# Kernel optimization log

Hardware: AMD Instinct MI355X
Metric: run time of the kernel (lower is better)

## Reference

```python
"""Hybrid autoregressive decoder trunk: DEPTH post-norm (DeepNorm) layers.
Each layer has two sub-layers.
1. Gated parallel token-mixing sub-layer. Three branches read the same input through one combined input projection:
   (A) dilated sliding-window causal attention with (window, dilation) head groups (128,1), (512,4) and (2048,16), plus a shared T5 relative-position bias; per-head outputs of the groups are combined weighted by their softmax denominators.
   (B) chunked causal gMLP spatial gating.
   (C) S5 complex-diagonal state-space layer followed by a GLU.
   Each branch output is projected to D_MODEL, the branches are merged by per-channel sigmoid gates computed from the input, and one output projection follows.
2. SwiGLU FFN sub-layer.
Each sub-layer ends with x <- LayerNorm(alpha * x + sublayer(x)).
Input x: (BATCH, SEQ, D_MODEL) float32. Output: (BATCH, SEQ, D_MODEL).
"""
import math
import jax
import jax.numpy as jnp
from jax import lax
import numpy as np

D_MODEL = 2048
BATCH = 8
SEQ = 4096
DEPTH = 4

ATT_PATTERNS = ((128, 1), (512, 4), (2048, 16))
N_GROUPS_A = len(ATT_PATTERNS)
HEADS_PER_GROUP = 8
HEAD_DIM = 64
N_HEADS_A = N_GROUPS_A * HEADS_PER_GROUP
QKV_WIDTH_A = N_HEADS_A * HEAD_DIM
WIDTH_A = HEADS_PER_GROUP * HEAD_DIM
ATT_BLOCK = 128
N_REL_BUCKETS = 32
REL_MAX_DIST = 2048
NEG_INF = -1e30
CHUNK = 128
WIDTH_B = 768
N_GROUPS_B = 6
GROUP_B = WIDTH_B // N_GROUPS_B
WIDTH_C = 768
SSM_GROUP = 16
N_GROUPS_C = WIDTH_C // SSM_GROUP
SSM_STATE = 64
DT_MIN = 1e-3
DT_MAX = 1e-1
N_BRANCH = 3
D_FF = -(-8 * D_MODEL // (3 * 256)) * 256
ALPHA = (2 * DEPTH) ** 0.25
BETA = (8 * DEPTH) ** -0.25
IN_SPLIT = (QKV_WIDTH_A, QKV_WIDTH_A, QKV_WIDTH_A, 2 * WIDTH_B, WIDTH_C, N_BRANCH * D_MODEL)
IN_COLS = sum(IN_SPLIT)


def _layer_norm(x, g, b, eps=1e-5):
    xf = x.astype(jnp.float32)
    mu = jnp.mean(xf, axis=-1, keepdims=True)
    var = jnp.mean(jnp.square(xf - mu), axis=-1, keepdims=True)
    return ((xf - mu) * lax.rsqrt(var + eps) * g + b).astype(x.dtype)


def _t5_bucket(dist):
    max_exact = N_REL_BUCKETS // 2
    d = np.maximum(dist, 1).astype(np.float32)
    scale = (N_REL_BUCKETS - max_exact) / math.log(REL_MAX_DIST / max_exact)
    large = max_exact + (np.log(d / max_exact) * scale).astype(np.int32)
    large = np.minimum(large, N_REL_BUCKETS - 1)
    return np.where(dist < max_exact, dist, large).astype(np.int32)


def _band_steps():
    i = np.arange(ATT_BLOCK)[:, None]
    kk = np.arange(2 * ATT_BLOCK)[None, :]
    return ATT_BLOCK + i - kk


def _group_rel_bias(rel_bias, g, dilation):
    bucket = _t5_bucket(np.maximum(_band_steps(), 0) * dilation)
    cols = rel_bias[:, g * HEADS_PER_GROUP:(g + 1) * HEADS_PER_GROUP]
    return jnp.transpose(cols[bucket], (2, 0, 1)).astype(jnp.float32)


def _dilated_window_attention(q, k, v, bias, dilation, n_steps):
    '''Causal attention of position t over t - dilation*j, j = 0..n_steps.
    q, k, v: (B, S, H, hd). Returns o (B, S, H, hd) float32 and log-denominator (B, S, H).'''
    bsz, s, h, hd = q.shape
    L = s // dilation
    nb = -(-L // ATT_BLOCK)
    lp = nb * ATT_BLOCK

    def to_streams(t):
        t = t.reshape(bsz, L, dilation, h, hd).transpose(0, 2, 1, 3, 4)
        return jnp.pad(t, ((0, 0), (0, 0), (0, lp - L), (0, 0), (0, 0)))

    def to_band(t):
        t = jnp.pad(t, ((0, 0), (0, 0), (ATT_BLOCK, 0), (0, 0), (0, 0)))
        t = t.reshape(bsz, dilation, nb + 1, ATT_BLOCK, h, hd)
        return jnp.concatenate([t[:, :, :-1], t[:, :, 1:]], axis=3)

    qb = to_streams(q).reshape(bsz, dilation, nb, ATT_BLOCK, h, hd)
    kb = to_band(to_streams(k))
    vb = to_band(to_streams(v))
    steps = _band_steps()
    key_idx = (np.arange(nb)[:, None] - 1) * ATT_BLOCK + np.arange(2 * ATT_BLOCK)[None, :]
    mask = ((steps >= 0) & (steps <= n_steps))[None, None] & (key_idx >= 0)[:, None, None, :]
    logits = jnp.einsum('brnqhd,brnkhd->brnhqk', qb, kb, preferred_element_type=jnp.float32)
    logits = jnp.where(mask, logits * (hd ** -0.5) + bias, NEG_INF)
    m = jnp.max(logits, axis=-1, keepdims=True)
    p = jnp.exp(logits - m)
    den = jnp.sum(p, axis=-1, keepdims=True)
    o = jnp.einsum('brnhqk,brnkhd->brnqhd', p, vb.astype(jnp.float32)) / jnp.swapaxes(den, 3, 4)
    lse = jnp.swapaxes((m + jnp.log(den))[..., 0], 3, 4)
    o = o.reshape(bsz, dilation, lp, h, hd)[:, :, :L].transpose(0, 2, 1, 3, 4).reshape(bsz, s, h, hd)
    lse = lse.reshape(bsz, dilation, lp, h)[:, :, :L].transpose(0, 2, 1, 3).reshape(bsz, s, h)
    return o, lse


def _spatial_gating(z, ln_g, ln_b, w_s, b_s):
    '''z: (B, S, 2*WIDTH_B) after GELU. Returns u * (W_s LN(v) + b) within causal 128-chunks.'''
    bsz, s, _ = z.shape
    u, v = jnp.split(z, 2, axis=-1)
    v = _layer_norm(v, ln_g, ln_b)
    vc = v.reshape(bsz, s // CHUNK, CHUNK, N_GROUPS_B, GROUP_B)
    w = jnp.tril(w_s)
    mixed = jnp.einsum('gts,bnsgc->bntgc', w, vc) + jnp.transpose(b_s)[:, :, None]
    return u * mixed.reshape(bsz, s, WIDTH_B)


def _ssm_combine(e1, e2):
    a1r, a1i, b1r, b1i = e1
    a2r, a2i, b2r, b2i = e2
    return (a2r * a1r - a2i * a1i,
            a2r * a1i + a2i * a1r,
            a2r * b1r - a2i * b1i + b2r,
            a2r * b1i + a2i * b1r + b2i)


def _s5(u, lam_re, lam_im, log_dt, b_re, b_im, c_re, c_im, d_skip):
    '''u: (B, S, WIDTH_C). Per group g: x_t = Abar x_{t-1} + Bbar u_t; y_t = Re(C x_t) + D u_t.'''
    bsz, s, _ = u.shape
    f32 = jnp.float32
    uf = u.astype(f32)
    ug = uf.reshape(bsz, s, N_GROUPS_C, SSM_GROUP)
    lr = lam_re.astype(f32)
    li = lam_im.astype(f32)
    dt = jnp.exp(log_dt.astype(f32))[:, None]
    mag = jnp.exp(lr * dt)
    ab_re = mag * jnp.cos(li * dt)
    ab_im = mag * jnp.sin(li * dt)
    nrm = lr * lr + li * li
    cr = ((ab_re - 1.0) * lr + ab_im * li) / nrm
    ci = (ab_im * lr - (ab_re - 1.0) * li) / nrm
    bb_re = cr[..., None] * b_re - ci[..., None] * b_im
    bb_im = cr[..., None] * b_im + ci[..., None] * b_re
    bu_re = jnp.einsum('bsgh,gph->bsgp', ug, bb_re.astype(f32))
    bu_im = jnp.einsum('bsgh,gph->bsgp', ug, bb_im.astype(f32))
    a_re = jnp.broadcast_to(ab_re[None, None], (1, s, N_GROUPS_C, SSM_STATE))
    a_im = jnp.broadcast_to(ab_im[None, None], (1, s, N_GROUPS_C, SSM_STATE))
    _, _, xr, xi = lax.associative_scan(_ssm_combine, (a_re, a_im, bu_re, bu_im), axis=1)
    y = (jnp.einsum('bsgp,ghp->bsgh', xr, c_re.astype(f32))
         - jnp.einsum('bsgp,ghp->bsgh', xi, c_im.astype(f32)))
    return y.reshape(bsz, s, WIDTH_C) + d_skip.astype(f32) * uf


def setup_inputs(seed: int = 0) -> dict:
    key = jax.random.key(seed)
    ks = iter(jax.random.split(key, 32))
    nrm = lambda shape, scale: jax.random.normal(next(ks), shape, jnp.float32) * scale
    gain = lambda shape: 1.0 + nrm(shape, 0.02)
    n_idx = jnp.arange(SSM_STATE, dtype=jnp.float32)
    return {
        'x': nrm((BATCH, SEQ, D_MODEL), 1.0),
        'w_in': nrm((DEPTH, D_MODEL, IN_COLS), D_MODEL ** -0.5),
        'b_in': nrm((DEPTH, IN_COLS), 0.02),
        'rel_bias': nrm((N_REL_BUCKETS, N_HEADS_A), 0.1),
        'sgu_ln_g': gain((DEPTH, WIDTH_B)),
        'sgu_ln_b': nrm((DEPTH, WIDTH_B), 0.02),
        'w_s': nrm((DEPTH, N_GROUPS_B, CHUNK, CHUNK), CHUNK ** -0.5),
        'b_s': gain((DEPTH, N_GROUPS_B, CHUNK)),
        'lam_re': -0.5 + nrm((DEPTH, N_GROUPS_C, SSM_STATE), 0.01),
        'lam_im': math.pi * n_idx + nrm((DEPTH, N_GROUPS_C, SSM_STATE), 0.01),
        'log_dt': jax.random.uniform(next(ks), (DEPTH, N_GROUPS_C), jnp.float32,
                                     minval=math.log(DT_MIN), maxval=math.log(DT_MAX)),
        'b_re': nrm((DEPTH, N_GROUPS_C, SSM_STATE, SSM_GROUP), (2 * SSM_GROUP) ** -0.5),
        'b_im': nrm((DEPTH, N_GROUPS_C, SSM_STATE, SSM_GROUP), (2 * SSM_GROUP) ** -0.5),
        'c_re': nrm((DEPTH, N_GROUPS_C, SSM_GROUP, SSM_STATE), SSM_STATE ** -0.5),
        'c_im': nrm((DEPTH, N_GROUPS_C, SSM_GROUP, SSM_STATE), SSM_STATE ** -0.5),
        'd_skip': nrm((DEPTH, WIDTH_C), 1.0),
        'w_glu': nrm((DEPTH, WIDTH_C, WIDTH_C), WIDTH_C ** -0.5),
        'b_glu': nrm((DEPTH, WIDTH_C), 0.02),
        'w_pa': nrm((DEPTH, WIDTH_A, D_MODEL), WIDTH_A ** -0.5),
        'w_pb': nrm((DEPTH, WIDTH_B, D_MODEL), WIDTH_B ** -0.5),
        'w_pc': nrm((DEPTH, WIDTH_C, D_MODEL), WIDTH_C ** -0.5),
        'w_o': nrm((DEPTH, D_MODEL, D_MODEL), BETA * D_MODEL ** -0.5),
        'ln1_g': gain((DEPTH, D_MODEL)),
        'ln1_b': nrm((DEPTH, D_MODEL), 0.02),
        'w_ffn_in': nrm((DEPTH, D_MODEL, 2 * D_FF), D_MODEL ** -0.5),
        'w_ffn_out': nrm((DEPTH, D_FF, D_MODEL), BETA * D_FF ** -0.5),
        'ln2_g': gain((DEPTH, D_MODEL)),
        'ln2_b': nrm((DEPTH, D_MODEL), 0.02),
    }


def reference(x, w_in, b_in, rel_bias, sgu_ln_g, sgu_ln_b, w_s, b_s, lam_re, lam_im, log_dt,
              b_re, b_im, c_re, c_im, d_skip, w_glu, b_glu, w_pa, w_pb, w_pc, w_o,
              ln1_g, ln1_b, w_ffn_in, w_ffn_out, ln2_g, ln2_b):
    dt = x.dtype
    bsz, s, _ = x.shape
    offs = np.cumsum(IN_SPLIT)[:-1].tolist()
    group_bias = [_group_rel_bias(rel_bias, g, dil) for g, (_, dil) in enumerate(ATT_PATTERNS)]
    for l in range(DEPTH):
        proj = x @ w_in[l] + b_in[l]
        q, k, v, zb, uc, gl = jnp.split(proj, offs, axis=-1)
        q = q.reshape(bsz, s, N_HEADS_A, HEAD_DIM)
        k = k.reshape(bsz, s, N_HEADS_A, HEAD_DIM)
        v = v.reshape(bsz, s, N_HEADS_A, HEAD_DIM)
        outs, lses = [], []
        for g, (window, dil) in enumerate(ATT_PATTERNS):
            sl = slice(g * HEADS_PER_GROUP, (g + 1) * HEADS_PER_GROUP)
            o_g, lse_g = _dilated_window_attention(q[:, :, sl], k[:, :, sl], v[:, :, sl],
                                                   group_bias[g], dil, window // dil)
            outs.append(o_g)
            lses.append(lse_g)
        wts = jax.nn.softmax(jnp.stack(lses, axis=0), axis=0)
        ya = jnp.sum(wts[..., None] * jnp.stack(outs, axis=0), axis=0)
        ya = ya.reshape(bsz, s, WIDTH_A).astype(dt)
        yb = _spatial_gating(jax.nn.gelu(zb), sgu_ln_g[l], sgu_ln_b[l], w_s[l], b_s[l]).astype(dt)
        yc = jax.nn.gelu(_s5(uc, lam_re[l], lam_im[l], log_dt[l], b_re[l], b_im[l],
                             c_re[l], c_im[l], d_skip[l]))
        yc = (yc * jax.nn.sigmoid(yc @ w_glu[l] + b_glu[l])).astype(dt)
        gates = jax.nn.sigmoid(gl.reshape(bsz, s, N_BRANCH, D_MODEL))
        merged = (gates[:, :, 0] * (ya @ w_pa[l]) + gates[:, :, 1] * (yb @ w_pb[l])
                  + gates[:, :, 2] * (yc @ w_pc[l]))
        x = _layer_norm(ALPHA * x + merged @ w_o[l], ln1_g[l], ln1_b[l]).astype(dt)
        gate_f, up = jnp.split(x @ w_ffn_in[l], 2, axis=-1)
        f = (jax.nn.silu(gate_f) * up) @ w_ffn_out[l]
        x = _layer_norm(ALPHA * x + f, ln2_g[l], ln2_b[l]).astype(dt)
    return x
```

## Files before the change

kernel.hip:

```cpp
#include <hip/hip_runtime.h>
#include <cstdio>
#include <cstdint>

#ifndef MK_MULTI
#define MK_MULTI 0
#endif

#define GAS __attribute__((address_space(1)))
#define LAS __attribute__((address_space(3)))
typedef unsigned short bf16_t;
typedef short bf16x8 __attribute__((ext_vector_type(8)));
typedef float f32x4 __attribute__((ext_vector_type(4)));
typedef float f32x2 __attribute__((ext_vector_type(2)));
typedef float f32x16 __attribute__((ext_vector_type(16)));
typedef unsigned u32x4 __attribute__((ext_vector_type(4)));
typedef unsigned u32x2 __attribute__((ext_vector_type(2)));

constexpr int DM = 2048, BATCH = 8, SEQ = 4096, DEPTH = 4, MTOK = BATCH * SEQ;
constexpr int NCOLS_IN = 13056, DFF = 5632;
constexpr float ALPHA = 1.681792830507429f;
constexpr float LN_EPS = 1e-5f;
constexpr float LOG2E = 1.4426950408889634f, LN2 = 0.6931471805599453f;
constexpr int NPH = 14;

__device__ const unsigned char T5B[3][129] = {
 {0,1,2,3,4,5,6,7,8,9,10,11,12,13,14,15,16,16,16,16,16,16,17,17,17,17,17,17,17,17,18,18,18,18,18,18,18,18,18,18,19,19,19,19,19,19,19,19,19,19,19,19,19,19,20,20,20,20,20,20,20,20,20,20,20,20,20,20,20,20,20,20,20,21,21,21,21,21,21,21,21,21,21,21,21,21,21,21,21,21,21,21,21,21,21,21,21,21,21,22,22,22,22,22,22,22,22,22,22,22,22,22,22,22,22,22,22,22,22,22,22,22,22,22,22,22,22,22,22},
 {0,4,8,12,16,16,17,17,18,18,19,19,19,19,20,20,20,20,20,21,21,21,21,21,21,22,22,22,22,22,22,22,22,22,23,23,23,23,23,23,23,23,23,23,23,23,24,24,24,24,24,24,24,24,24,24,24,24,24,24,24,24,25,25,25,25,25,25,25,25,25,25,25,25,25,25,25,25,25,25,25,25,25,26,26,26,26,26,26,26,26,26,26,26,26,26,26,26,26,26,26,26,26,26,26,26,26,26,26,26,26,26,26,27,27,27,27,27,27,27,27,27,27,27,27,27,27,27,27},
 {0,16,18,19,20,21,21,22,22,23,23,23,24,24,24,24,25,25,25,25,25,26,26,26,26,26,26,26,26,27,27,27,27,27,27,27,27,27,27,28,28,28,28,28,28,28,28,28,28,28,28,28,29,29,29,29,29,29,29,29,29,29,29,29,29,29,29,29,29,29,30,30,30,30,30,30,30,30,30,30,30,30,30,30,30,30,30,30,30,30,30,30,30,30,30,31,31,31,31,31,31,31,31,31,31,31,31,31,31,31,31,31,31,31,31,31,31,31,31,31,31,31,31,31,31,31,31,31,31}};

typedef __bf16 bf16x2_t __attribute__((ext_vector_type(2)));
__device__ __forceinline__ unsigned cvt_pk_bf16(float lo, float hi) { const f32x2 v = {lo, hi}; return __builtin_bit_cast(unsigned, __builtin_convertvector(v, bf16x2_t)); }
__device__ __forceinline__ float bf_lo(unsigned w) { return __uint_as_float(w << 16); }
__device__ __forceinline__ float bf_hi(unsigned w) { return __uint_as_float(w & 0xffff0000u); }
__device__ __forceinline__ float fast_sigmoid(float x) { return __builtin_amdgcn_rcpf(1.0f + __builtin_amdgcn_exp2f(-LOG2E * x)); }
__device__ __forceinline__ float gelu_tanh(float x) {
    const float u = x * (1.0f + 0.044715f * x * x);
    return x * __builtin_amdgcn_rcpf(1.0f + __builtin_amdgcn_exp2f(-2.0f * 0.7978845608028654f * LOG2E * u));
}
__device__ __forceinline__ float silu(float x) { return x * fast_sigmoid(x); }
__device__ __forceinline__ void unpack8(const u32x4 w, float (&f)[8]) {
    f[0] = bf_lo(w.x); f[1] = bf_hi(w.x); f[2] = bf_lo(w.y); f[3] = bf_hi(w.y); f[4] = bf_lo(w.z); f[5] = bf_hi(w.z); f[6] = bf_lo(w.w); f[7] = bf_hi(w.w);
}
__device__ __forceinline__ u32x4 pack8(const float (&f)[8]) {
    u32x4 w; w.x = cvt_pk_bf16(f[0], f[1]); w.y = cvt_pk_bf16(f[2], f[3]); w.z = cvt_pk_bf16(f[4], f[5]); w.w = cvt_pk_bf16(f[6], f[7]); return w;
}
__device__ __forceinline__ float shfl_xor_l(float v, int o, int lane) { return __int_as_float(__builtin_amdgcn_ds_bpermute((lane ^ o) << 2, __float_as_int(v))); }
__device__ __forceinline__ float wave_sum(float v, int lane) {
#pragma unroll
    for (int o = 1; o < 64; o <<= 1) v += shfl_xor_l(v, o, lane);
    return v;
}

namespace pg8 {
constexpr int BM = 256, BK = 64, HALF = 128, HTB = HALF * BK * 2, STAGE_BYTES = 8 * HTB, NXCD = 8, WGM = 8;
__host__ __device__ __forceinline__ int lds_byte(int r, int c) { const int st = (r >> 4) * 2 + (c >> 5), rr = r & 15, cc = c & 31, ob = rr * 64 + cc * 2; return st * 1024 + (ob ^ (((ob >> 9) & 1) << 5)); }
__host__ __device__ __forceinline__ void stage_rc(int b, int& R, int& C) { const int st = b / 1024, sb = b % 1024, swz = sb ^ (((sb >> 9) & 1) << 5); R = (st >> 1) * 16 + swz / 64; C = (st & 1) * 32 + (swz % 64) / 2; }
__host__ __device__ __forceinline__ int perm32(int rho) { const int n = rho >> 4, i = rho & 15; return 8 * (i >> 2) + 4 * n + (i & 3); }

struct Unit { int pm, pn, g; };
struct OpDesc { unsigned rs, ks; int cshift; unsigned cstride; };
// ... 480 lines not shown
        for (int p = 0; p < 64; ++p) {
            const float c_r = cre[(g * 16 + hp) * 64 + p], c_i = cim[(g * 16 + hp) * 64 + p];
            const f32x2 pw = PW[(size_t)(g * 64 + p) * 65 + j], bb = BB[(size_t)(g * 64 + p) * 16 + h];
            const float wr_ = c_r * pw.x - c_i * pw.y, wi_ = c_r * pw.y + c_i * pw.x;
            s += wr_ * bb.x - wi_ * bb.y;
        }
        KJ[i] = s;
    }
}
__device__ __forceinline__ void phase_s5mats(const Frame& F, kptr_t kp, int l) {
    unsigned char* ws = KWS(kp);
    const int gt = F.vcu * 512 + F.tid, NGT = F.G * 512;
    const f32x2* PW = (const f32x2*)(ws + WS_TAB + (size_t)l * TAB_LAYER + TAB_PW); const f32x2* BB = (const f32x2*)(ws + WS_TAB + (size_t)l * TAB_LAYER + TAB_BB);
    const float* KJ = (const float*)(ws + WS_MISC + MS_KJ);
    bf16_t* BT = (bf16_t*)(ws + WS_S5BT);
    for (int i = gt; i < 48 * 1152 * 128; i += NGT) {
        const int ch = i & 127, row = (i >> 7) % 1152, g = (i >> 7) / 1152;
        const int k0 = ch * 8, s = k0 >> 4, h0 = k0 & 15;
        float v[8];
        if (row < 1024) {
            const int t = row >> 4, hp = row & 15;
            if (s <= t) { const float* kq = KJ + (((size_t)g * 64 + (t - s)) * 16 + hp) * 16 + h0; const f32x4 k0v = *(const f32x4*)kq, k1v = *(const f32x4*)(kq + 4);
                v[0] = k0v[0]; v[1] = k0v[1]; v[2] = k0v[2]; v[3] = k0v[3]; v[4] = k1v[0]; v[5] = k1v[1]; v[6] = k1v[2]; v[7] = k1v[3]; }
            else {
#pragma unroll
                for (int j = 0; j < 8; ++j) v[j] = 0.f; }
        } else {
            const int r2 = row - 1024, ri = r2 >> 6, p = r2 & 63;
            const f32x2 pw = PW[(size_t)(g * 64 + p) * 65 + (63 - s)];
#pragma unroll
            for (int j = 0; j < 8; ++j) { const f32x2 bb = BB[(size_t)(g * 64 + p) * 16 + h0 + j]; v[j] = ri ? (pw.x * bb.y + pw.y * bb.x) : (pw.x * bb.x - pw.y * bb.y); }
        }
        *(u32x4*)(BT + ((size_t)g * 1152 + row) * 1024 + k0) = pack8(v);
    }
    const float* cre = KIN(kp, I_CRE) + (size_t)l * 48 * 16 * 64; const float* cim = KIN(kp, I_CIM) + (size_t)l * 48 * 16 * 64;
    bf16_t* QM = (bf16_t*)(ws + WS_S5QM);
    for (int i = gt; i < 48 * 1024 * 32; i += NGT) {
        const int ch = i & 31, row = (i >> 5) & 1023, g = i >> 15;
        const int t = row >> 4, hp = row & 15, k0 = ch * 8;
        float v[8];
        if (k0 < 128) {
            const int ri = k0 >> 6, p0 = k0 & 63;
#pragma unroll
            for (int j = 0; j < 8; ++j) { const int p = p0 + j; const float c_r = cre[(g * 16 + hp) * 64 + p], c_i = cim[(g * 16 + hp) * 64 + p]; const f32x2 pw = PW[(size_t)(g * 64 + p) * 65 + t + 1];
                v[j] = ri ? -(c_r * pw.y + c_i * pw.x) : (c_r * pw.x - c_i * pw.y); }
        } else {
#pragma unroll
            for (int j = 0; j < 8; ++j) v[j] = 0.f;
        }
        *(u32x4*)(QM + ((size_t)g * 1024 + row) * 256 + k0) = pack8(v);
    }
}

__device__ __forceinline__ void attn_wave(const Frame& F, unsigned char* ws, int g, int b, int h, int blk, const LAS float* tab) {
    const int lane = F.lane, q = lane & 31, hh = lane >> 5;
    const int dil = (g == 0) ? 1 : (g == 1 ? 4 : 16), Ls = SEQ / dil, nblk = Ls / 32;
    const int c = blk / nblk, m0 = (blk % nblk) * 32;
    const int gh = g * 8 + h;
    bf16_t* Qb = (bf16_t*)(ws + WS_Q); const bf16_t* Kb = (const bf16_t*)(ws + WS_K); const bf16_t* VT = (const bf16_t*)(ws + WS_VT);
    const size_t tq = (size_t)b * SEQ + (size_t)(m0 + q) * dil + c;
    bf16_t* qrow = Qb + tq * 1536 + gh * 64;
    bf16x8 qf[4];
#pragma unroll
    for (int s = 0; s < 4; ++s) qf[s] = *(const bf16x8*)(qrow + s * 16 + hh * 8);
    const int jmin = (m0 < 128) ? (128 - m0) / 32 : 0;
    f32x16 sc[5];
    const LAS float* tb = tab + gh * 192;
    float mx = -3.0e38f;
#pragma unroll
    for (int j = 0; j < 5; ++j) {
        if (j >= jmin) {
            const int mk = m0 - 128 + 32 * j + q;
            const bf16_t* krow = Kb + ((size_t)b * SEQ + (size_t)mk * dil + c) * 1536 + gh * 64;
            f32x16 acc;
#pragma unroll
            for (int i = 0; i < 16; ++i) acc[i] = 0.f;
#pragma unroll
            for (int s = 0; s < 4; ++s) { const bf16x8 kf = *(const bf16x8*)(krow + s * 16 + hh * 8); acc = __builtin_amdgcn_mfma_f32_32x32x16_bf16(kf, qf[s], acc, 0, 0, 0); }
#pragma unroll
            for (int i = 0; i < 16; ++i) { const int ki = (i & 3) + 8 * (i >> 2) + 4 * hh; const float v = acc[i] + tb[159 + q - 32 * j - ki]; acc[i] = v; mx = fmaxf(mx, v); }
            sc[j] = acc;
        }
    }
    mx = fmaxf(mx, shfl_xor_l(mx, 32, lane));
    float den = 0.f;
    f32x16 o0, o1;
#pragma unroll
    for (int i = 0; i < 16; ++i) { o0[i] = 0.f; o1[i] = 0.f; }
#pragma unroll
    for (int j = 0; j < 5; ++j) {
        if (j >= jmin) {
            float p[16];
#pragma unroll
            for (int i = 0; i < 16; ++i) { p[i] = __builtin_amdgcn_exp2f(sc[j][i] - mx); den += p[i]; }
            const size_t vcol = (size_t)b * SEQ + (size_t)c * Ls + (m0 - 128 + 32 * j);
#pragma unroll
            for (int s = 0; s < 2; ++s) {
                union { bf16x8 v; unsigned w[4]; } pf;
#pragma unroll
                for (int e = 0; e < 4; ++e) pf.w[e] = cvt_pk_bf16(p[8 * s + 2 * e], p[8 * s + 2 * e + 1]);
#pragma unroll
                for (int d = 0; d < 2; ++d) {
                    const bf16_t* vrow = VT + (size_t)(gh * 64 + d * 32 + q) * MTOK + vcol + 16 * s + 4 * hh;
                    union { bf16x8 v; u32x2 h2[2]; } vf;
                    vf.h2[0] = *(const u32x2*)vrow; vf.h2[1] = *(const u32x2*)(vrow + 8);
                    if (d == 0) o0 = __builtin_amdgcn_mfma_f32_32x32x16_bf16(vf.v, pf.v, o0, 0, 0, 0);
                    else        o1 = __builtin_amdgcn_mfma_f32_32x32x16_bf16(vf.v, pf.v, o1, 0, 0, 0);
                }
            }
        }
    }
    den += shfl_xor_l(den, 32, lane);
    const float rden = 1.0f / den;
#pragma unroll
    for (int d = 0; d < 2; ++d)
#pragma unroll
        for (int gq = 0; gq < 4; ++gq) { const f32x16& o = d ? o1 : o0; u32x2 w; w.x = cvt_pk_bf16(o[4 * gq] * rden, o[4 * gq + 1] * rden); w.y = cvt_pk_bf16(o[4 * gq + 2] * rden, o[4 * gq + 3] * rden);
            *(u32x2*)(qrow + d * 32 + 8 * gq + 4 * hh) = w; }
    if (hh == 0) ((float*)(ws + WS_LSE))[tq * 24 + gh] = (mx + __builtin_amdgcn_logf(den)) * LN2;
}
__device__ __forceinline__ void phase_attention(const Frame& F, kptr_t kp) {
    unsigned char* ws = KWS(kp);
    LAS float* tab = (LAS float*)(F.lds + RING_OFF);
    const float* rel = KIN(kp, I_REL);
    for (int i = F.tid; i < 24 * 192; i += 512) { const int gh = i / 192, idx = i % 192, steps = idx - 31, g = gh >> 3;
        tab[i] = (steps >= 0 && steps <= 128) ? rel[(int)T5B[g][steps] * 24 + gh] * LOG2E : -1.0e30f; }
    __syncthreads();
    for (int u = F.vcu; u < 3072; u += F.G) {
        const int g = u >> 10, r = u & 1023, b = r >> 7, r2 = r & 127, h = r2 >> 4, blk = (r2 & 15) * 8 + F.wave;
        attn_wave(F, ws, g, b, h, blk, tab);
    }
    __syncthreads();
}

__device__ __forceinline__ void phase_gmlp(const Frame& F, kptr_t kp, int l) {
    unsigned char* ws = KWS(kp);
    LAS float* part = (LAS float*)(F.lds + RING_OFF);
    LAS f32x2* stat = (LAS f32x2*)(F.lds + RING_OFF + 4096);
    const bf16_t* VGT = (const bf16_t*)(ws + WS_VGT); const bf16_t* U = (const bf16_t*)(ws + WS_U); bf16_t* YB = (bf16_t*)(ws + WS_YB);
    const bf16_t* WT = (const bf16_t*)(ws + WS_MISC + MS_WTRIL);
    const float* lng = KIN(kp, I_SLNG) + l * 768; const float* lnb = KIN(kp, I_SLNB) + l * 768; const float* bs = KIN(kp, I_BS) + l * 768;
    const int lane = F.lane, q = lane & 31, hh = lane >> 5;
    for (int ck = F.vcu; ck < MTOK / 128; ck += F.G) {
        const size_t tok0 = (size_t)ck * 128;
        { const int tt = F.tid & 127, pt = F.tid >> 7; float s = 0.f, s2 = 0.f;
          for (int ch = pt * 192; ch < pt * 192 + 192; ++ch) { const float v = __uint_as_float((unsigned)VGT[(size_t)ch * MTOK + tok0 + tt] << 16); s += v; s2 += v * v; }
          part[(pt * 128 + tt) * 2] = s; part[(pt * 128 + tt) * 2 + 1] = s2; }
        __syncthreads();
        if (F.tid < 128) { float s = 0.f, s2 = 0.f;
#pragma unroll
            for (int pt = 0; pt < 4; ++pt) { s += part[(pt * 128 + F.tid) * 2]; s2 += part[(pt * 128 + F.tid) * 2 + 1]; }
            const float mean = s * (1.0f / 768.0f), var = fmaxf(s2 * (1.0f / 768.0f) - mean * mean, 0.f);
            stat[F.tid] = (f32x2){mean, 1.0f / sqrtf(var + LN_EPS)}; }
        __syncthreads();
        const int ct = F.wave & 3, tta = (F.wave >> 2) ? 1 : 0, ttb = (F.wave >> 2) ? 2 : 3;
        for (int g = 0; g < 6; ++g) {
            const int cch = g * 128 + ct * 32 + q;
            const float gg = lng[cch], gb = lnb[cch];
            const bf16_t* vrow = VGT + (size_t)cch * MTOK + tok0;
            const bf16_t* wa = WT + ((size_t)g * 128 + tta * 32 + q) * 128; const bf16_t* wb = WT + ((size_t)g * 128 + ttb * 32 + q) * 128;
            f32x16 ca, cb;
#pragma unroll
            for (int i = 0; i < 16; ++i) { ca[i] = 0.f; cb[i] = 0.f; }
            for (int ks = 0; ks < 2 * ttb + 2; ++ks) {
                const int s0 = 16 * ks + 8 * hh;
                float vv[8]; unpack8(*(const u32x4*)(vrow + s0), vv);
#pragma unroll
                for (int j = 0; j < 8; ++j) { const f32x2 st = stat[s0 + j]; vv[j] = (vv[j] - st.x) * st.y * gg + gb; }
                union { bf16x8 v; u32x4 w; } af; af.w = pack8(vv);
                const bf16x8 bfb = *(const bf16x8*)(wb + s0);
                cb = __builtin_amdgcn_mfma_f32_32x32x16_bf16(af.v, bfb, cb, 0, 0, 0);
                if (ks < 2 * tta + 2) { const bf16x8 bfa = *(const bf16x8*)(wa + s0); ca = __builtin_amdgcn_mfma_f32_32x32x16_bf16(af.v, bfa, ca, 0, 0, 0); }
            }
#pragma unroll
            for (int w2 = 0; w2 < 2; ++w2) {
                const int tt = w2 ? ttb : tta; const f32x16& cc = w2 ? cb : ca;
                const int t = tt * 32 + q; const float bsv = bs[g * 128 + t];
                const size_t rowoff = (tok0 + t) * 768 + g * 128 + ct * 32 + 4 * hh;
#pragma unroll
                for (int gq = 0; gq < 4; ++gq) { const u32x2 uw = *(const u32x2*)(U + rowoff + 8 * gq);
                    u32x2 w; w.x = cvt_pk_bf16(bf_lo(uw.x) * (cc[4 * gq] + bsv), bf_hi(uw.x) * (cc[4 * gq + 1] + bsv)); w.y = cvt_pk_bf16(bf_lo(uw.y) * (cc[4 * gq + 2] + bsv), bf_hi(uw.y) * (cc[4 * gq + 3] + bsv));
                    *(u32x2*)(YB + rowoff + 8 * gq) = w; }
            }
        }
        __syncthreads();
    }
}

__device__ __forceinline__ void phase_carry_combine(const Frame& F, kptr_t kp, int l) {
    unsigned char* ws = KWS(kp);
    const int gt = F.vcu * 512 + F.tid, NGT = F.G * 512;
    const f32x2* PW = (const f32x2*)(ws + WS_TAB + (size_t)l * TAB_LAYER + TAB_PW);
    const float* E = (const float*)(ws + WS_E); bf16_t* XIN = (bf16_t*)(ws + WS_XIN);
    for (int i = gt; i < BATCH * 48 * 64; i += NGT) {
        const int p = i & 63, g = (i >> 6) % 48, b = (i >> 6) / 48;
        const f32x2 aT = PW[(size_t)(g * 64 + p) * 65 + 64];
        float xr = 0.f, xi = 0.f;
        for (int c = 0; c < 64; ++c) {
            const int n = b * 64 + c;
            bf16_t* xo = XIN + ((size_t)g * 512 + n) * 256;
            xo[p] = (bf16_t)(cvt_pk_bf16(xr, 0.f) & 0xffffu); xo[64 + p] = (bf16_t)(cvt_pk_bf16(xi, 0.f) & 0xffffu); xo[128 + p] = 0; xo[192 + p] = 0;
            const float er = E[((size_t)n * 48 + g) * 128 + p], ei = E[((size_t)n * 48 + g) * 128 + 64 + p];
            const float nr = aT.x * xr - aT.y * xi + er, ni = aT.x * xi + aT.y * xr + ei; xr = nr; xi = ni;
        }
    }
    const bf16_t* O = (const bf16_t*)(ws + WS_Q); const float* LSE = (const float*)(ws + WS_LSE); bf16_t* YA = (bf16_t*)(ws + WS_YA);
    for (size_t i = gt; i < (size_t)MTOK * 64; i += NGT) {
        const size_t tok = i >> 6; const int h = (int)(i >> 3) & 7, ch = (int)i & 7;
        const float l0 = LSE[tok * 24 + h], l1 = LSE[tok * 24 + 8 + h], l2 = LSE[tok * 24 + 16 + h];
        const float mx = fmaxf(l0, fmaxf(l1, l2));
        float w0 = __builtin_amdgcn_exp2f((l0 - mx) * LOG2E), w1 = __builtin_amdgcn_exp2f((l1 - mx) * LOG2E), w2 = __builtin_amdgcn_exp2f((l2 - mx) * LOG2E);
        const float rs = 1.0f / (w0 + w1 + w2); w0 *= rs; w1 *= rs; w2 *= rs;
        float o0[8], o1[8], o2[8];
        unpack8(*(const u32x4*)(O + tok * 1536 + h * 64 + ch * 8), o0); unpack8(*(const u32x4*)(O + tok * 1536 + 512 + h * 64 + ch * 8), o1); unpack8(*(const u32x4*)(O + tok * 1536 + 1024 + h * 64 + ch * 8), o2);
#pragma unroll
        for (int j = 0; j < 8; ++j) o0[j] = w0 * o0[j] + w1 * o1[j] + w2 * o2[j];
        *(u32x4*)(YA + tok * 512 + h * 64 + ch * 8) = pack8(o0);
    }
}

__device__ __forceinline__ void phase_ln(const Frame& F, kptr_t kp, const float* gam, const float* bet, bool write_bf16) {
    const int gw = F.vcu * NWAVES + F.wave, NGW = F.G * NWAVES;
    bf16_t* XB = (bf16_t*)(KWS(kp) + WS_XB);
    for (int r = gw; r < MTOK; r += NGW) {
        f32x4* xr = (f32x4*)(KOUT(kp) + (size_t)r * DM) + F.lane;
        f32x4 v[8]; float s = 0.f;
#pragma unroll
        for (int j = 0; j < 8; ++j) { v[j] = xr[64 * j]; s += (v[j][0] + v[j][1]) + (v[j][2] + v[j][3]); }
        const float mean = wave_sum(s, F.lane) * (1.0f / DM); float s2 = 0.f;
#pragma unroll
        for (int j = 0; j < 8; ++j) { v[j] = v[j] - mean; s2 += (v[j][0] * v[j][0] + v[j][1] * v[j][1]) + (v[j][2] * v[j][2] + v[j][3] * v[j][3]); }
        const float rstd = 1.0f / sqrtf(wave_sum(s2, F.lane) * (1.0f / DM) + LN_EPS);
        u32x2* ob = (u32x2*)(XB + (size_t)r * DM) + F.lane;
#pragma unroll
        for (int j = 0; j < 8; ++j) { const f32x4 gg = *((const f32x4*)gam + F.lane + 64 * j), bb = *((const f32x4*)bet + F.lane + 64 * j);
            const f32x4 o = v[j] * rstd * gg + bb; xr[64 * j] = o;
            if (write_bf16) { u32x2 w; w.x = cvt_pk_bf16(o[0], o[1]); w.y = cvt_pk_bf16(o[2], o[3]); ob[64 * j] = w; } }
    }
}

__global__ void __launch_bounds__(NWAVES * 64, 2) mk_fwd(Args args) {
    extern __shared__ __attribute__((aligned(16))) unsigned char lds_raw[];
    LAS unsigned char* const lds = (LAS unsigned char*)lds_raw;
    int wave_s = __builtin_amdgcn_readfirstlane((int)threadIdx.x >> 6); asm volatile("" : "+s"(wave_s));
    for (int u = threadIdx.x; u < (LDS_BYTES - LDSCTL_OFF) / 4; u += NWAVES * 64) ((LAS unsigned*)(lds + LDSCTL_OFF))[u] = 0u;
    __syncthreads();
#if MK_MULTI
#define GRID_BAR() do {} while (0)
#else
    (void)xcd_barrier_post((unsigned*)(args.ws + WS_CTL) + CW_BAR, (volatile LAS unsigned*)(lds + MISC_OFF) + 8);
#define GRID_BAR() do { PH_REFRESH(); unsigned* bp_ = (unsigned*)(ws + WS_CTL) + CW_BAR; asm volatile("" : "+s"(bp_)); XcdBarrier b_; b_.bar = bp_; b_.x = xb_xcc_id(); b_.st = (volatile LAS unsigned*)(lds + MISC_OFF) + 8; xcd_barrier(b_, F.tid == 0); } while (0)
#endif
    const int lo = args.ph_lo, hi = args.ph_hi;
#define IN(k) (lo <= (k) && (k) < hi)
#define SEAM(k) do { if (IN((k) + 1)) GRID_BAR(); } while (0)
    LAS unsigned char* const ring = lds + RING_OFF;

#define PH_BEGIN() kptr_t kp = (kptr_t)__builtin_amdgcn_kernarg_segment_ptr(); asm volatile("" : "+s"(kp)); unsigned char* ws = KWS(kp); \
        int bx = (int)blockIdx.x; asm volatile("" : "+s"(bx)); unsigned wz_ = (unsigned)wave_s << 6; asm volatile("" : "+s"(wz_)); int tid_ = (int)__builtin_amdgcn_mbcnt_hi(~0u, __builtin_amdgcn_mbcnt_lo(~0u, wz_)); int G_ = (int)gridDim.x; asm volatile("" : "+s"(G_)); \
        Frame F; F.lds = lds; F.tid = tid_; F.lane = tid_ & 63; F.wave = wave_s; F.G = G_; F.vcu = (G_ % 8 == 0) ? (bx % 8) * (G_ / 8) + bx / 8 : bx;
#define PH_REFRESH() do { unsigned wz2_ = (unsigned)wave_s << 6; asm volatile("" : "+s"(wz2_)); F.tid = (int)__builtin_amdgcn_mbcnt_hi(~0u, __builtin_amdgcn_mbcnt_lo(~0u, wz2_)); F.lane = F.tid & 63; } while (0)
    if (IN(0)) { PH_BEGIN(); phase_tables(F, kp); SEAM(0); }
    for (int l = 0; l < DEPTH; ++l) {
        const int pb = 1 + l * NPH;
        if (IN(pb + 0)) { PH_BEGIN(); phase_convert(F, kp, l); SEAM(pb + 0); }
        if (IN(pb + 1)) { PH_BEGIN(); phase_kj(F, kp, l); SEAM(pb + 1); }
        if (IN(pb + 2)) { PH_BEGIN(); phase_s5mats(F, kp, l); SEAM(pb + 2); }
        if (IN(pb + 3)) { PH_BEGIN();
            const float* biasr = (const float*)(ws + WS_MISC + MS_BIASR);
            { pg8::DenseSched S; S.init(ws + WS_XB, ws + WS_WIN, MTOK, 10752, DM, F.G, bx);
              EpiInProj E{(bf16_t*)(ws + WS_Q), (bf16_t*)(ws + WS_K), (bf16_t*)(ws + WS_U), (bf16_t*)(ws + WS_UC), (bf16_t*)(ws + WS_GATES), biasr};
              pg8::gemm_phase(F.tid, ring, DM, pg8::dense_op(DM), pg8::dense_op(DM), S, E); }
            PH_REFRESH();
            { pg8::SwapSched S; S.nM = 5; S.nwg = 5 * 128; S.G = F.G; S.c = bx; S.dil = 1; S.W = (const char*)(ws + WS_WIN) + (size_t)10752 * DM * 2; S.X = (const char*)(ws + WS_XB);
              EpiSwap E{(bf16_t*)(ws + WS_VT), (bf16_t*)(ws + WS_VGT), biasr + 10752, 2};
              pg8::OpDesc dB = pg8::dense_op(DM);
              pg8::gemm_phase(F.tid, ring, DM, pg8::dense_op(DM), dB, S, E); }
            PH_REFRESH();
            { pg8::SwapSched S; S.nM = 2; S.nwg = 2 * 128; S.G = F.G; S.c = bx; S.dil = 4; S.W = (const char*)(ws + WS_WIN) + (size_t)12032 * DM * 2; S.X = (const char*)(ws + WS_XB);
              EpiSwap E{(bf16_t*)(ws + WS_VT) + (size_t)512 * MTOK, (bf16_t*)(ws + WS_VGT), biasr + 12032, 2};
              pg8::OpDesc dB = pg8::dense_op(DM); dB.rs = 4u * DM * 2u;
              pg8::gemm_phase(F.tid, ring, DM, pg8::dense_op(DM), dB, S, E); }
            PH_REFRESH();
            { pg8::SwapSched S; S.nM = 2; S.nwg = 2 * 128; S.G = F.G; S.c = bx; S.dil = 16; S.W = (const char*)(ws + WS_WIN) + (size_t)12544 * DM * 2; S.X = (const char*)(ws + WS_XB);
              EpiSwap E{(bf16_t*)(ws + WS_VT) + (size_t)1024 * MTOK, (bf16_t*)(ws + WS_VGT), biasr + 12544, 2};
              pg8::OpDesc dB = pg8::dense_op(DM); dB.rs = 16u * DM * 2u;
              pg8::gemm_phase(F.tid, ring, DM, pg8::dense_op(DM), dB, S, E); }
            SEAM(pb + 3);
        }
        if (IN(pb + 4)) { PH_BEGIN();
            { pg8::GroupSched S; S.nM = 2; S.nN = 5; S.nwg = 480; S.G = F.G; S.c = bx;
              S.A = (const char*)(ws + WS_UC); S.gA = 32; S.tA = (size_t)256 * 49152 * 2;
              S.B = (const char*)(ws + WS_S5BT); S.gB = (size_t)1152 * 1024 * 2; S.tB = (size_t)256 * 1024 * 2;
              pg8::OpDesc dA; dA.rs = 49152u * 2u; dA.ks = 4u * 768u * 2u; dA.cshift = 4; dA.cstride = 768u * 2u;
              EpiS5A E{(bf16_t*)(ws + WS_YI), (float*)(ws + WS_E)};
              pg8::gemm_phase(F.tid, ring, 1024, dA, pg8::dense_op(1024), S, E); }
            PH_REFRESH();
            phase_gmlp(F, kp, l);
            phase_attention(F, kp);
            SEAM(pb + 4);
        }
        if (IN(pb + 5)) { PH_BEGIN(); phase_carry_combine(F, kp, l); SEAM(pb + 5); }
        if (IN(pb + 6)) { PH_BEGIN();
            pg8::GroupSched S; S.nM = 2; S.nN = 4; S.nwg = 384; S.G = F.G; S.c = bx;
            S.A = (const char*)(ws + WS_XIN); S.gA = (size_t)512 * 256 * 2; S.tA = (size_t)256 * 256 * 2;
            S.B = (const char*)(ws + WS_S5QM); S.gB = (size_t)1024 * 256 * 2; S.tB = (size_t)256 * 256 * 2;
            EpiS5B E{(const bf16_t*)(ws + WS_YI), (const bf16_t*)(ws + WS_UC), KIN(kp, I_DSK) + l * 768, (bf16_t*)(ws + WS_YC)};
            pg8::gemm_phase(F.tid, ring, 256, pg8::dense_op(256), pg8::dense_op(256), S, E);
            SEAM(pb + 6);
        }
        if (IN(pb + 7)) { PH_BEGIN();
            pg8::DenseSched S; S.init(ws + WS_YC, ws + WS_WGLU, MTOK, 768, 768, F.G, bx);
            EpiGlu E{(const bf16_t*)(ws + WS_YC), KIN(kp, I_BGLU) + l * 768, (bf16_t*)(ws + WS_YC2)};
            pg8::gemm_phase(F.tid, ring, 768, pg8::dense_op(768), pg8::dense_op(768), S, E);
            SEAM(pb + 7);
        }
        if (IN(pb + 8)) { PH_BEGIN();
            { pg8::DenseSched S; S.init(ws + WS_YA, ws + WS_WPA, MTOK, DM, 512, F.G, bx);
              EpiMerge<false> E{(const bf16_t*)(ws + WS_GATES), (bf16_t*)(ws + WS_MERGED)};
              pg8::gemm_phase(F.tid, ring, 512, pg8::dense_op(512), pg8::dense_op(512), S, E); }
            PH_REFRESH();
            { pg8::DenseSched S; S.init(ws + WS_YB, ws + WS_WPB, MTOK, DM, 768, F.G, bx);
              EpiMerge<true> E{(const bf16_t*)(ws + WS_GATES) + 2048, (bf16_t*)(ws + WS_MERGED)};
              pg8::gemm_phase(F.tid, ring, 768, pg8::dense_op(768), pg8::dense_op(768), S, E); }
            PH_REFRESH();
            { pg8::DenseSched S; S.init(ws + WS_YC2, ws + WS_WPC, MTOK, DM, 768, F.G, bx);
              EpiMerge<true> E{(const bf16_t*)(ws + WS_GATES) + 4096, (bf16_t*)(ws + WS_MERGED)};
              pg8::gemm_phase(F.tid, ring, 768, pg8::dense_op(768), pg8::dense_op(768), S, E); }
            SEAM(pb + 8);
        }
        if (IN(pb + 9)) { PH_BEGIN();
            pg8::DenseSched S; S.init(ws + WS_MERGED, ws + WS_WO, MTOK, DM, DM, F.G, bx);
            EpiResid E{(l == 0) ? KIN(kp, I_X) : (const float*)KOUT(kp), KOUT(kp)};
            pg8::gemm_phase(F.tid, ring, DM, pg8::dense_op(DM), pg8::dense_op(DM), S, E);
            SEAM(pb + 9);
        }
        if (IN(pb + 10)) { PH_BEGIN(); phase_ln(F, kp, KIN(kp, I_LN1G) + l * DM, KIN(kp, I_LN1B) + l * DM, true); SEAM(pb + 10); }
        if (IN(pb + 11)) { PH_BEGIN();
            pg8::DenseSched S; S.init(ws + WS_XB, ws + WS_WFF1, MTOK, 2 * DFF, DM, F.G, bx);
            EpiSwiglu E{(bf16_t*)(ws + WS_H)};
            pg8::gemm_phase(F.tid, ring, DM, pg8::dense_op(DM), pg8::dense_op(DM), S, E);
            SEAM(pb + 11);
        }
        if (IN(pb + 12)) { PH_BEGIN();
            pg8::DenseSched S; S.init(ws + WS_H, ws + WS_WFF2, MTOK, DM, DFF, F.G, bx);
            EpiResid E{(const float*)KOUT(kp), KOUT(kp)};
            pg8::gemm_phase(F.tid, ring, DFF, pg8::dense_op(DFF), pg8::dense_op(DFF), S, E);
            SEAM(pb + 12);
        }
        if (IN(pb + 13)) { PH_BEGIN(); phase_ln(F, kp, KIN(kp, I_LN2G) + l * DM, KIN(kp, I_LN2B) + l * DM, l + 1 < DEPTH); SEAM(pb + 13); }
    }
#undef IN
#undef SEAM
}

// ... 26 lines not shown
```

Baseline: 20.22 ms.

## Stage attention K/V tiles in LDS per workgroup and vectorize gMLP stats

The attention phase now loads a shared 384-row K tile and a 64-dim V tile for each 256-query block into LDS cooperatively, so the eight waves reuse overlapping window keys instead of each wave re-reading them from global memory. Causal-edge blocks are handled by additive masking rather than skipping. The gMLP layernorm statistics pass now uses 16-byte vector loads split across 32 partitions, and the gating MFMA loop is fully unrolled to a fixed 8 steps, removing the triangular early exit. A compile-time repeat macro is added for timing probes but is inactive by default. The change adds per-block barriers and performs extra MFMAs on masked tiles.

```diff
diff --git a/kernel.hip b/kernel.hip
--- a/kernel.hip
+++ b/kernel.hip
@@ -6,6 +6,10 @@
 #define MK_MULTI 0
 #endif
 
+#ifndef MK_REPEAT
+#define MK_REPEAT (-1)
+#endif
+#define REP(tag) for (int rep_ = 0; rep_ < ((MK_REPEAT) == (tag) ? 2 : 1); ++rep_)
 #define GAS __attribute__((address_space(1)))
 #define LAS __attribute__((address_space(3)))
 typedef unsigned short bf16_t;
@@ -592,104 +596,118 @@
     }
 }
 
-__device__ __forceinline__ void attn_wave(const Frame& F, unsigned char* ws, int g, int b, int h, int blk, const LAS float* tab) {
-    const int lane = F.lane, q = lane & 31, hh = lane >> 5;
-    const int dil = (g == 0) ? 1 : (g == 1 ? 4 : 16), Ls = SEQ / dil, nblk = Ls / 32;
-    const int c = blk / nblk, m0 = (blk % nblk) * 32;
-    const int gh = g * 8 + h;
+constexpr int ATT_KROW = 144, ATT_VROW = 776;
+constexpr int ATT_K_OFF = 0, ATT_V_OFF = 384 * ATT_KROW, ATT_TAB_OFF = ATT_V_OFF + 64 * ATT_VROW;
+static_assert(ATT_TAB_OFF + 24 * 192 * 4 <= RING_BYTES, "attention LDS map");
+__device__ __forceinline__ void phase_attention(const Frame& F, kptr_t kp, const bool dry) {
+    unsigned char* ws = KWS(kp);
+    LAS unsigned char* lk = F.lds + RING_OFF + ATT_K_OFF; LAS unsigned char* lv = F.lds + RING_OFF + ATT_V_OFF;
+    LAS float* tab = (LAS float*)(F.lds + RING_OFF + ATT_TAB_OFF);
+    const float* rel = KIN(kp, I_REL);
+    for (int i = F.tid; i < 24 * 192; i += 512) { const int gh = i / 192, idx = i % 192, steps = idx - 31, g = gh >> 3;
+        tab[i] = (steps >= 0 && steps <= 128) ? rel[(int)T5B[g][steps] * 24 + gh] * LOG2E : -1.0e30f; }
     bf16_t* Qb = (bf16_t*)(ws + WS_Q); const bf16_t* Kb = (const bf16_t*)(ws + WS_K); const bf16_t* VT = (const bf16_t*)(ws + WS_VT);
-    const size_t tq = (size_t)b * SEQ + (size_t)(m0 + q) * dil + c;
-    bf16_t* qrow = Qb + tq * 1536 + gh * 64;
-    bf16x8 qf[4];
-#pragma unroll
-    for (int s = 0; s < 4; ++s) qf[s] = *(const bf16x8*)(qrow + s * 16 + hh * 8);
-    const int jmin = (m0 < 128) ? (128 - m0) / 32 : 0;
-    f32x16 sc[5];
-    const LAS float* tb = tab + gh * 192;
-    float mx = -3.0e38f;
-#pragma unroll
-    for (int j = 0; j < 5; ++j) {
-        if (j >= jmin) {
-            const int mk = m0 - 128 + 32 * j + q;
-            const bf16_t* krow = Kb + ((size_t)b * SEQ + (size_t)mk * dil + c) * 1536 + gh * 64;
+    const int lane = F.lane, q = lane & 31, hh = lane >> 5, w = F.wave;
+    for (int u = F.vcu; u < 3072; u += F.G) {
+        const int g = u >> 10, r = u & 1023, b = r >> 7, r2 = r & 127, h = r2 >> 4, blk8 = r2 & 15;
+        const int dil = (g == 0) ? 1 : (g == 1 ? 4 : 16), Ls = SEQ / dil, nb8 = Ls / 256;
+        const int c = blk8 / nb8, M0 = (blk8 % nb8) * 256, gh = g * 8 + h;
+        const size_t tq = (size_t)b * SEQ + (size_t)(M0 + 32 * w + q) * dil + c;
+        bf16_t* qrow = Qb + tq * 1536 + gh * 64;
+        bf16x8 qf[4];
+#pragma unroll
+        for (int s = 0; s < 4; ++s) qf[s] = *(const bf16x8*)(qrow + s * 16 + hh * 8);
+        { u32x4 kr[6], vr[6];
+#pragma unroll
+          for (int i = 0; i < 6; ++i) { const int idx = F.tid + 512 * i, row = idx >> 3, ch = idx & 7; int pos = M0 - 128 + row; pos = pos < 0 ? 0 : pos;
+              kr[i] = *(const u32x4*)(Kb + ((size_t)b * SEQ + (size_t)pos * dil + c) * 1536 + gh * 64 + ch * 8); }
+#pragma unroll
+          for (int i = 0; i < 6; ++i) { const int idx = F.tid + 512 * i, dim = idx / 48, ch = idx % 48; int pos = M0 - 128 + ch * 8; pos = pos < 0 ? 0 : pos;
+              vr[i] = *(const u32x4*)(VT + (size_t)(gh * 64 + dim) * MTOK + (size_t)b * SEQ + (size_t)c * Ls + pos); }
+#pragma unroll
+          for (int i = 0; i < 6; ++i) { const int idx = F.tid + 512 * i, row = idx >> 3, ch = idx & 7; *(LAS u32x4*)(lk + row * ATT_KROW + ch * 16) = kr[i]; }
+#pragma unroll
+          for (int i = 0; i < 6; ++i) { const int idx = F.tid + 512 * i, dim = idx / 48, ch = idx % 48; LAS unsigned char* d = lv + dim * ATT_VROW + ch * 16;
+              *(LAS u32x2*)d = (u32x2){vr[i].x, vr[i].y}; *(LAS u32x2*)(d + 8) = (u32x2){vr[i].z, vr[i].w}; } }
+        __syncthreads();
+        const int jmin = (M0 == 0 && w < 4) ? 4 - w : 0;
+        const LAS float* tb = tab + gh * 192;
+        f32x16 sc[5];
+        float mx = -3.0e38f;
+#pragma unroll
+        for (int j = 0; j < 5; ++j) {
+            const LAS unsigned char* krow = lk + (32 * w + 32 * j + q) * ATT_KROW + hh * 16;
             f32x16 acc;
 #pragma unroll
             for (int i = 0; i < 16; ++i) acc[i] = 0.f;
 #pragma unroll
-            for (int s = 0; s < 4; ++s) { const bf16x8 kf = *(const bf16x8*)(krow + s * 16 + hh * 8); acc = __builtin_amdgcn_mfma_f32_32x32x16_bf16(kf, qf[s], acc, 0, 0, 0); }
-#pragma unroll
-            for (int i = 0; i < 16; ++i) { const int ki = (i & 3) + 8 * (i >> 2) + 4 * hh; const float v = acc[i] + tb[159 + q - 32 * j - ki]; acc[i] = v; mx = fmaxf(mx, v); }
+            for (int s = 0; s < 4; ++s) { const bf16x8 kf = *(const LAS bf16x8*)(krow + s * 32); acc = __builtin_amdgcn_mfma_f32_32x32x16_bf16(kf, qf[s], acc, 0, 0, 0); }
+            const float tmask = (j < jmin) ? -1.0e30f : 0.f;
+#pragma unroll
+            for (int i = 0; i < 16; ++i) { const int ki = (i & 3) + 8 * (i >> 2) + 4 * hh; const float v = acc[i] + tb[159 + q - 32 * j - ki] + tmask; acc[i] = v; mx = fmaxf(mx, v); }
             sc[j] = acc;
         }
-    }
-    mx = fmaxf(mx, shfl_xor_l(mx, 32, lane));
-    float den = 0.f;
-    f32x16 o0, o1;
-#pragma unroll
-    for (int i = 0; i < 16; ++i) { o0[i] = 0.f; o1[i] = 0.f; }
-#pragma unroll
-    for (int j = 0; j < 5; ++j) {
-        if (j >= jmin) {
+        mx = fmaxf(mx, shfl_xor_l(mx, 32, lane));
+        float den = 0.f;
+        f32x16 o0, o1;
+#pragma unroll
+        for (int i = 0; i < 16; ++i) { o0[i] = 0.f; o1[i] = 0.f; }
+#pragma unroll
+        for (int j = 0; j < 5; ++j) {
             float p[16];
 #pragma unroll
             for (int i = 0; i < 16; ++i) { p[i] = __builtin_amdgcn_exp2f(sc[j][i] - mx); den += p[i]; }
-            const size_t vcol = (size_t)b * SEQ + (size_t)c * Ls + (m0 - 128 + 32 * j);
 #pragma unroll
             for (int s = 0; s < 2; ++s) {
-                union { bf16x8 v; unsigned w[4]; } pf;
-#pragma unroll
-                for (int e = 0; e < 4; ++e) pf.w[e] = cvt_pk_bf16(p[8 * s + 2 * e], p[8 * s + 2 * e + 1]);
+                union { bf16x8 v; unsigned w4[4]; } pf;
+#pragma unroll
+                for (int e = 0; e < 4; ++e) pf.w4[e] = cvt_pk_bf16(p[8 * s + 2 * e], p[8 * s + 2 * e + 1]);
 #pragma unroll
                 for (int d = 0; d < 2; ++d) {
-                    const bf16_t* vrow = VT + (size_t)(gh * 64 + d * 32 + q) * MTOK + vcol + 16 * s + 4 * hh;
+                    const LAS unsigned char* vrow = lv + (d * 32 + q) * ATT_VROW + (32 * w + 32 * j + 16 * s + 4 * hh) * 2;
                     union { bf16x8 v; u32x2 h2[2]; } vf;
-                    vf.h2[0] = *(const u32x2*)vrow; vf.h2[1] = *(const u32x2*)(vrow + 8);
+                    vf.h2[0] = *(const LAS u32x2*)vrow; vf.h2[1] = *(const LAS u32x2*)(vrow + 16);
                     if (d == 0) o0 = __builtin_amdgcn_mfma_f32_32x32x16_bf16(vf.v, pf.v, o0, 0, 0, 0);
                     else        o1 = __builtin_amdgcn_mfma_f32_32x32x16_bf16(vf.v, pf.v, o1, 0, 0, 0);
                 }
             }
         }
-    }
-    den += shfl_xor_l(den, 32, lane);
-    const float rden = 1.0f / den;
-#pragma unroll
-    for (int d = 0; d < 2; ++d)
-#pragma unroll
-        for (int gq = 0; gq < 4; ++gq) { const f32x16& o = d ? o1 : o0; u32x2 w; w.x = cvt_pk_bf16(o[4 * gq] * rden, o[4 * gq + 1] * rden); w.y = cvt_pk_bf16(o[4 * gq + 2] * rden, o[4 * gq + 3] * rden);
-            *(u32x2*)(qrow + d * 32 + 8 * gq + 4 * hh) = w; }
-    if (hh == 0) ((float*)(ws + WS_LSE))[tq * 24 + gh] = (mx + __builtin_amdgcn_logf(den)) * LN2;
-}
-__device__ __forceinline__ void phase_attention(const Frame& F, kptr_t kp) {
-    unsigned char* ws = KWS(kp);
-    LAS float* tab = (LAS float*)(F.lds + RING_OFF);
-    const float* rel = KIN(kp, I_REL);
-    for (int i = F.tid; i < 24 * 192; i += 512) { const int gh = i / 192, idx = i % 192, steps = idx - 31, g = gh >> 3;
-        tab[i] = (steps >= 0 && steps <= 128) ? rel[(int)T5B[g][steps] * 24 + gh] * LOG2E : -1.0e30f; }
-    __syncthreads();
-    for (int u = F.vcu; u < 3072; u += F.G) {
-        const int g = u >> 10, r = u & 1023, b = r >> 7, r2 = r & 127, h = r2 >> 4, blk = (r2 & 15) * 8 + F.wave;
-        attn_wave(F, ws, g, b, h, blk, tab);
-    }
-    __syncthreads();
+        den += shfl_xor_l(den, 32, lane);
+        const float rden = 1.0f / den;
+        bf16_t* orow = dry ? (bf16_t*)(ws + WS_YC) + tq * 1536 + gh * 64 : qrow;
+#pragma unroll
+        for (int d = 0; d < 2; ++d)
+#pragma unroll
+            for (int gq = 0; gq < 4; ++gq) { const f32x16& o = d ? o1 : o0; u32x2 wv; wv.x = cvt_pk_bf16(o[4 * gq] * rden, o[4 * gq + 1] * rden); wv.y = cvt_pk_bf16(o[4 * gq + 2] * rden, o[4 * gq + 3] * rden);
+                *(u32x2*)(orow + d * 32 + 8 * gq + 4 * hh) = wv; }
+        if (hh == 0 && !dry) ((float*)(ws + WS_LSE))[tq * 24 + gh] = (mx + __builtin_amdgcn_logf(den)) * LN2;
+        __syncthreads();
+    }
 }
 
 __device__ __forceinline__ void phase_gmlp(const Frame& F, kptr_t kp, int l) {
     unsigned char* ws = KWS(kp);
     LAS float* part = (LAS float*)(F.lds + RING_OFF);
-    LAS f32x2* stat = (LAS f32x2*)(F.lds + RING_OFF + 4096);
+    LAS f32x2* stat = (LAS f32x2*)(F.lds + RING_OFF + 32768);
     const bf16_t* VGT = (const bf16_t*)(ws + WS_VGT); const bf16_t* U = (const bf16_t*)(ws + WS_U); bf16_t* YB = (bf16_t*)(ws + WS_YB);
     const bf16_t* WT = (const bf16_t*)(ws + WS_MISC + MS_WTRIL);
     const float* lng = KIN(kp, I_SLNG) + l * 768; const float* lnb = KIN(kp, I_SLNB) + l * 768; const float* bs = KIN(kp, I_BS) + l * 768;
     const int lane = F.lane, q = lane & 31, hh = lane >> 5;
     for (int ck = F.vcu; ck < MTOK / 128; ck += F.G) {
         const size_t tok0 = (size_t)ck * 128;
-        { const int tt = F.tid & 127, pt = F.tid >> 7; float s = 0.f, s2 = 0.f;
-          for (int ch = pt * 192; ch < pt * 192 + 192; ++ch) { const float v = __uint_as_float((unsigned)VGT[(size_t)ch * MTOK + tok0 + tt] << 16); s += v; s2 += v * v; }
-          part[(pt * 128 + tt) * 2] = s; part[(pt * 128 + tt) * 2 + 1] = s2; }
+        { const int t8 = (F.tid & 15) * 8, pt = F.tid >> 4; float sm[8], sq[8];
+#pragma unroll
+          for (int j = 0; j < 8; ++j) { sm[j] = 0.f; sq[j] = 0.f; }
+#pragma unroll 6
+          for (int i = 0; i < 24; ++i) { float v[8]; unpack8(*(const u32x4*)(VGT + (size_t)(pt * 24 + i) * MTOK + tok0 + t8), v);
+#pragma unroll
+              for (int j = 0; j < 8; ++j) { sm[j] += v[j]; sq[j] += v[j] * v[j]; } }
+#pragma unroll
+          for (int j = 0; j < 8; ++j) { part[(pt * 128 + t8 + j) * 2] = sm[j]; part[(pt * 128 + t8 + j) * 2 + 1] = sq[j]; } }
         __syncthreads();
         if (F.tid < 128) { float s = 0.f, s2 = 0.f;
-#pragma unroll
-            for (int pt = 0; pt < 4; ++pt) { s += part[(pt * 128 + F.tid) * 2]; s2 += part[(pt * 128 + F.tid) * 2 + 1]; }
+#pragma unroll 8
+            for (int pt = 0; pt < 32; ++pt) { s += part[(pt * 128 + F.tid) * 2]; s2 += part[(pt * 128 + F.tid) * 2 + 1]; }
             const float mean = s * (1.0f / 768.0f), var = fmaxf(s2 * (1.0f / 768.0f) - mean * mean, 0.f);
             stat[F.tid] = (f32x2){mean, 1.0f / sqrtf(var + LN_EPS)}; }
         __syncthreads();
@@ -702,15 +720,16 @@
             f32x16 ca, cb;
 #pragma unroll
             for (int i = 0; i < 16; ++i) { ca[i] = 0.f; cb[i] = 0.f; }
-            for (int ks = 0; ks < 2 * ttb + 2; ++ks) {
+#pragma unroll
+            for (int ks = 0; ks < 8; ++ks) {
                 const int s0 = 16 * ks + 8 * hh;
                 float vv[8]; unpack8(*(const u32x4*)(vrow + s0), vv);
 #pragma unroll
                 for (int j = 0; j < 8; ++j) { const f32x2 st = stat[s0 + j]; vv[j] = (vv[j] - st.x) * st.y * gg + gb; }
                 union { bf16x8 v; u32x4 w; } af; af.w = pack8(vv);
-                const bf16x8 bfb = *(const bf16x8*)(wb + s0);
+                const bf16x8 bfb = *(const bf16x8*)(wb + s0), bfa = *(const bf16x8*)(wa + s0);
                 cb = __builtin_amdgcn_mfma_f32_32x32x16_bf16(af.v, bfb, cb, 0, 0, 0);
-                if (ks < 2 * tta + 2) { const bf16x8 bfa = *(const bf16x8*)(wa + s0); ca = __builtin_amdgcn_mfma_f32_32x32x16_bf16(af.v, bfa, ca, 0, 0, 0); }
+                ca = __builtin_amdgcn_mfma_f32_32x32x16_bf16(af.v, bfa, ca, 0, 0, 0);
             }
 #pragma unroll
             for (int w2 = 0; w2 < 2; ++w2) {
@@ -803,10 +822,10 @@
     if (IN(0)) { PH_BEGIN(); phase_tables(F, kp); SEAM(0); }
     for (int l = 0; l < DEPTH; ++l) {
         const int pb = 1 + l * NPH;
-        if (IN(pb + 0)) { PH_BEGIN(); phase_convert(F, kp, l); SEAM(pb + 0); }
+        if (IN(pb + 0)) { PH_BEGIN(); REP(0) phase_convert(F, kp, l); SEAM(pb + 0); }
         if (IN(pb + 1)) { PH_BEGIN(); phase_kj(F, kp, l); SEAM(pb + 1); }
         if (IN(pb + 2)) { PH_BEGIN(); phase_s5mats(F, kp, l); SEAM(pb + 2); }
-        if (IN(pb + 3)) { PH_BEGIN();
+        if (IN(pb + 3)) { PH_BEGIN(); REP(3) {
             const float* biasr = (const float*)(ws + WS_MISC + MS_BIASR);
             { pg8::DenseSched S; S.init(ws + WS_XB, ws + WS_WIN, MTOK, 10752, DM, F.G, bx);
               EpiInProj E{(bf16_t*)(ws + WS_Q), (bf16_t*)(ws + WS_K), (bf16_t*)(ws + WS_U), (bf16_t*)(ws + WS_UC), (bf16_t*)(ws + WS_GATES), biasr};
@@ -826,6 +845,7 @@
               EpiSwap E{(bf16_t*)(ws + WS_VT) + (size_t)1024 * MTOK, (bf16_t*)(ws + WS_VGT), biasr + 12544, 2};
               pg8::OpDesc dB = pg8::dense_op(DM); dB.rs = 16u * DM * 2u;
               pg8::gemm_phase(F.tid, ring, DM, pg8::dense_op(DM), dB, S, E); }
+            PH_REFRESH(); }
             SEAM(pb + 3);
         }
         if (IN(pb + 4)) { PH_BEGIN();
@@ -836,11 +856,12 @@
               EpiS5A E{(bf16_t*)(ws + WS_YI), (float*)(ws + WS_E)};
               pg8::gemm_phase(F.tid, ring, 1024, dA, pg8::dense_op(1024), S, E); }
             PH_REFRESH();
-            phase_gmlp(F, kp, l);
-            phase_attention(F, kp);
+            REP(41) phase_gmlp(F, kp, l);
+            if ((MK_REPEAT) == 42) phase_attention(F, kp, true);
+            phase_attention(F, kp, false);
             SEAM(pb + 4);
         }
-        if (IN(pb + 5)) { PH_BEGIN(); phase_carry_combine(F, kp, l); SEAM(pb + 5); }
+        if (IN(pb + 5)) { PH_BEGIN(); REP(5) phase_carry_combine(F, kp, l); SEAM(pb + 5); }
         if (IN(pb + 6)) { PH_BEGIN();
             pg8::GroupSched S; S.nM = 2; S.nN = 4; S.nwg = 384; S.G = F.G; S.c = bx;
             S.A = (const char*)(ws + WS_XIN); S.gA = (size_t)512 * 256 * 2; S.tA = (size_t)256 * 256 * 2;
```

Result: faster. 19.42 ms (-4.0%).
